# Kernel optimization log

Hardware: AMD Instinct MI355X
Metric: run time of the kernel (lower is better)

Reference implementation:

```python
import math
import jax
import jax.numpy as jnp
from jax import lax

D_MODEL = 1024
BATCH = 8
SEQ = 2048
DEPTH = 2

GRID_W = 64
CTX_LEN = 256
N_MIXERS = 2
N_MLA = (DEPTH + 1) // 2
N_HYENA = DEPTH // 2

MLA_HEADS = 16
QK_NOPE = 64
QK_ROPE = 32
QK_DIM = QK_NOPE + QK_ROPE
V_HEAD = 64
Q_LORA = 512
KV_LORA = 256
ROPE_THETA = 10000.0
Q_BLOCK = 128

HY_BANDS = 16
HY_POS_DIM = 1 + 2 * HY_BANDS
HY_FILTER_HIDDEN = 64
HY_DECAY_SLOW = math.log(100.0) / 1.5
HY_DECAY_FAST = math.log(100.0) / 0.3
HY_FILTER_INIT = 0.02

D_FF = 2816

EPS = 1e-6
F32 = jnp.float32


def rmsnorm(x, g):
    xf = x.astype(F32)
    y = xf * lax.rsqrt(jnp.mean(xf * xf, axis=-1, keepdims=True) + EPS)
    return (y * g.astype(F32)).astype(x.dtype)


def modulate(h, shift, scale):
    return h * (1 + scale) + shift


def dwconv3(x, w, b):
    xp = jnp.pad(x, ((0, 0), (1, 1), (0, 0)))
    return xp[:, :-2] * w[0] + xp[:, 1:-1] * w[1] + xp[:, 2:] * w[2] + b


def axial_rope_tables(rows):
    row = jnp.repeat(jnp.arange(rows, dtype=F32), GRID_W)
    col = jnp.tile(jnp.arange(GRID_W, dtype=F32), rows)
    half = QK_ROPE // 2
    inv_freq = ROPE_THETA ** (-jnp.arange(0, half, 2, dtype=F32) / half)
    ang_r = row[:, None] * inv_freq
    ang_c = col[:, None] * inv_freq
    ang = jnp.concatenate([ang_r, ang_r, ang_c, ang_c], axis=-1)
    return jnp.cos(ang), jnp.sin(ang)


def apply_axial_rope(x, cos, sin):
    q = QK_ROPE // 4
    xf = x.astype(F32)
    rot = jnp.concatenate([-xf[..., q:2 * q], xf[..., :q], -xf[..., 3 * q:], xf[..., 2 * q:3 * q]], axis=-1)
    return (xf * cos + rot * sin).astype(x.dtype)


def mla_queries(h, w_dq, g_q, w_uq, cos, sin):
    B, L, _ = h.shape
    cq = rmsnorm(h @ w_dq, g_q)
    q = (cq @ w_uq).reshape(B, L, MLA_HEADS, QK_DIM)
    q_nope, q_pe = q[..., :QK_NOPE], q[..., QK_NOPE:]
    if cos is not None:
        q_pe = apply_axial_rope(q_pe, cos[None, :, None, :], sin[None, :, None, :])
    return jnp.concatenate([q_nope, q_pe], axis=-1)


def mla_keys_values(h, w_dkv, g_kv, w_uk, w_uv, cos, sin):
    B, L, _ = h.shape
    kv = h @ w_dkv
    ckv = rmsnorm(kv[..., :KV_LORA], g_kv)
    k_pe = kv[..., KV_LORA:]
    if cos is not None:
        k_pe = apply_axial_rope(k_pe, cos[None], sin[None])
    k_nope = (ckv @ w_uk).reshape(B, L, MLA_HEADS, QK_NOPE)
    v = (ckv @ w_uv).reshape(B, L, MLA_HEADS, V_HEAD)
    k_pe = jnp.broadcast_to(k_pe[:, :, None, :], (B, L, MLA_HEADS, QK_ROPE))
    return jnp.concatenate([k_nope, k_pe], axis=-1), v


def block_attention(q, k, v):
    B, Lq, H, dk = q.shape
    nblk = Lq // Q_BLOCK
    scale = 1.0 / math.sqrt(dk)
    qb = q.reshape(B, nblk, Q_BLOCK, H, dk).transpose(1, 0, 2, 3, 4)

    def one_block(qblk):
        s = jnp.einsum('bqhd,bkhd->bhqk', qblk, k).astype(F32) * scale
        p = jax.nn.softmax(s, axis=-1).astype(v.dtype)
        return jnp.einsum('bhqk,bkhd->bqhd', p, v)

    o = lax.map(one_block, qb)
    return o.transpose(1, 0, 2, 3, 4).reshape(B, Lq, H * v.shape[-1])


def hyena_pos_features(L):
    t = jnp.linspace(0.0, 1.0, L, dtype=F32)
    w = 2.0 * math.pi * jnp.arange(L, dtype=F32) / L
    f = jnp.linspace(1e-4, HY_BANDS - 1, HY_BANDS, dtype=F32)
    z = jnp.concatenate([t[:, None], jnp.cos(w[:, None] * f), -jnp.sin(w[:, None] * f)], axis=-1)
    return t, z


def hyena_filters(L, f_w1, f_b1, f_freq1, f_w2, f_b2, f_freq2, f_w3, decay):
    t, z = hyena_pos_features(L)
    h = jnp.sin(f_freq1.astype(F32) * (z @ f_w1.astype(F32) + f_b1.astype(F32)))
    h = jnp.sin(f_freq2.astype(F32) * (h @ f_w2.astype(F32) + f_b2.astype(F32)))
    h = h @ f_w3.astype(F32)
    window = jnp.exp(-t[:, None] * jnp.abs(decay.astype(F32))[None, :])
    d = h.shape[1] // 2
    return h[:, :d] * window, h[:, d:] * window


def two_sided_fftconv(u, h_fwd, h_bwd):
    L = u.shape[1]
    filt = jnp.concatenate([h_fwd, jnp.zeros((1, h_fwd.shape[1]), F32), h_bwd[1:][::-1]], axis=0)
    filt_f = jnp.fft.rfft(filt, n=2 * L, axis=0)
    u_f = jnp.fft.rfft(u.astype(F32), n=2 * L, axis=1)
    y = jnp.fft.irfft(u_f * filt_f[None], n=2 * L, axis=1)[:, :L]
    return y.astype(u.dtype)


def hyena_mixer(u, w_in, b_in, conv_w, conv_b, f_w1, f_b1, f_freq1, f_w2, f_b2, f_freq2, f_w3, decay, d_bias, w_out, b_out):
    L = u.shape[1]
    z = dwconv3(u @ w_in + b_in, conv_w, conv_b)
    x1, x2, v = jnp.split(z, 3, axis=-1)
    h_fwd, h_bwd = hyena_filters(L, f_w1, f_b1, f_freq1, f_w2, f_b2, f_freq2, f_w3, decay)
    v = v * x2
    y = (two_sided_fftconv(v, h_fwd, h_bwd) + v * d_bias) * x1
    return y @ w_out + b_out


def conv_ffn(h, w_up, conv_w, conv_b, w_down):
    z = dwconv3(h @ w_up, conv_w, conv_b)
    a, g = jnp.split(z, 2, axis=-1)
    return (jax.nn.silu(g) * a) @ w_down


def setup_inputs(seed: int = 0) -> dict:
    key = jax.random.key(seed)
    ks = jax.random.split(key, 40)
    D = D_MODEL

    def nrm(i, shape, scale):
        return jax.random.normal(ks[i], shape, F32) * scale

    def gain(i, shape):
        return 1.0 + nrm(i, shape, 0.05)

    decay_base = jnp.linspace(HY_DECAY_SLOW, HY_DECAY_FAST, D, dtype=F32)
    return {
        'x': nrm(0, (BATCH, SEQ, D), 1.0),
        'c': nrm(1, (BATCH, D), 1.0),
        'ctx': nrm(2, (BATCH, CTX_LEN, D), 1.0),
        'c_ctx': nrm(3, (D,), 1.0),
        'mod_w': nrm(4, (DEPTH, D, 6 * D), D ** -0.5),
        'mod_b': nrm(5, (DEPTH, 6 * D), 0.02),
        'norm_mix_g': gain(6, (DEPTH, D)),
        'norm_ffn_g': gain(7, (DEPTH, D)),
        'mla_w_dq': nrm(8, (N_MLA, D, Q_LORA), D ** -0.5),
        'mla_g_q': gain(9, (N_MLA, Q_LORA)),
        'mla_w_uq': nrm(10, (N_MLA, Q_LORA, MLA_HEADS * QK_DIM), Q_LORA ** -0.5),
        'mla_w_dkv': nrm(11, (N_MLA, D, KV_LORA + QK_ROPE), D ** -0.5),
        'mla_g_kv': gain(12, (N_MLA, KV_LORA)),
        'mla_w_uk': nrm(13, (N_MLA, KV_LORA, MLA_HEADS * QK_NOPE), KV_LORA ** -0.5),
        'mla_w_uv': nrm(14, (N_MLA, KV_LORA, MLA_HEADS * V_HEAD), KV_LORA ** -0.5),
        'mla_w_o': nrm(15, (N_MLA, MLA_HEADS * V_HEAD, D), (MLA_HEADS * V_HEAD) ** -0.5),
        'hy_w_in': nrm(16, (N_HYENA, D, 3 * D), D ** -0.5),
        'hy_b_in': nrm(17, (N_HYENA, 3 * D), 0.02),
        'hy_conv_w': nrm(18, (N_HYENA, 3, 3 * D), 3 ** -0.5),
        'hy_conv_b': nrm(19, (N_HYENA, 3 * D), 0.02),
        'hy_f_w1': nrm(20, (N_HYENA, HY_POS_DIM, HY_FILTER_HIDDEN), HY_POS_DIM ** -0.5),
        'hy_f_b1': nrm(21, (N_HYENA, HY_FILTER_HIDDEN), 0.1),
        'hy_f_freq1': gain(22, (N_HYENA, HY_FILTER_HIDDEN)),
        'hy_f_w2': nrm(23, (N_HYENA, HY_FILTER_HIDDEN, HY_FILTER_HIDDEN), HY_FILTER_HIDDEN ** -0.5),
        'hy_f_b2': nrm(24, (N_HYENA, HY_FILTER_HIDDEN), 0.1),
        'hy_f_freq2': gain(25, (N_HYENA, HY_FILTER_HIDDEN)),
        'hy_f_w3': nrm(26, (N_HYENA, HY_FILTER_HIDDEN, 2 * D), HY_FILTER_INIT),
        'hy_decay': decay_base[None, :] * (1.0 + nrm(27, (N_HYENA, D), 0.05)),
        'hy_d_bias': nrm(28, (N_HYENA, D), 1.0),
        'hy_w_out': nrm(29, (N_HYENA, D, D), D ** -0.5),
        'hy_b_out': nrm(30, (N_HYENA, D), 0.02),
        'ffn_w_up': nrm(31, (DEPTH, D, 2 * D_FF), D ** -0.5),
        'ffn_conv_w': nrm(32, (DEPTH, 3, 2 * D_FF), 3 ** -0.5),
        'ffn_conv_b': nrm(33, (DEPTH, 2 * D_FF), 0.02),
        'ffn_w_down': nrm(34, (DEPTH, D_FF, D), D_FF ** -0.5),
        'final_g': gain(35, (D,)),
    }


def reference(x, c, ctx, c_ctx, mod_w, mod_b, norm_mix_g, norm_ffn_g,
              mla_w_dq, mla_g_q, mla_w_uq, mla_w_dkv, mla_g_kv, mla_w_uk, mla_w_uv, mla_w_o,
              hy_w_in, hy_b_in, hy_conv_w, hy_conv_b, hy_f_w1, hy_f_b1, hy_f_freq1, hy_f_w2, hy_f_b2,
              hy_f_freq2, hy_f_w3, hy_decay, hy_d_bias, hy_w_out, hy_b_out,
              ffn_w_up, ffn_conv_w, ffn_conv_b, ffn_w_down, final_g):
    L = x.shape[1]
    ROWS = L // GRID_W
    cos, sin = axial_rope_tables(ROWS)
    silu_c = jax.nn.silu(c)
    silu_cc = jax.nn.silu(c_ctx)
    h_ctx = ctx
    for i in range(DEPTH):
        last = i == DEPTH - 1
        j = i // N_MIXERS
        mod_x = silu_c @ mod_w[i] + mod_b[i]
        mod_c = silu_cc @ mod_w[i] + mod_b[i]
        sh1, sc1, g1, sh2, sc2, g2 = [m[:, None, :] for m in jnp.split(mod_x, 6, axis=-1)]
        csh1, csc1, cg1, csh2, csc2, cg2 = jnp.split(mod_c, 6, axis=-1)
        hx = modulate(rmsnorm(x, norm_mix_g[i]), sh1, sc1)
        if i % N_MIXERS == 0:
            hc = modulate(rmsnorm(h_ctx, norm_mix_g[i]), csh1, csc1)
            qx = mla_queries(hx, mla_w_dq[j], mla_g_q[j], mla_w_uq[j], cos, sin)
            kx, vx = mla_keys_values(hx, mla_w_dkv[j], mla_g_kv[j], mla_w_uk[j], mla_w_uv[j], cos, sin)
            kc, vc = mla_keys_values(hc, mla_w_dkv[j], mla_g_kv[j], mla_w_uk[j], mla_w_uv[j], None, None)
            ox = block_attention(qx, jnp.concatenate([kc, kx], axis=1), jnp.concatenate([vc, vx], axis=1))
            x = x + g1 * (ox @ mla_w_o[j])
            if not last:
                qc = mla_queries(hc, mla_w_dq[j], mla_g_q[j], mla_w_uq[j], None, None)
                oc = block_attention(qc, kc, vc)
                h_ctx = h_ctx + cg1 * (oc @ mla_w_o[j])
        else:
            hy = (hy_w_in[j], hy_b_in[j], hy_conv_w[j], hy_conv_b[j], hy_f_w1[j], hy_f_b1[j], hy_f_freq1[j],
                  hy_f_w2[j], hy_f_b2[j], hy_f_freq2[j], hy_f_w3[j], hy_decay[j], hy_d_bias[j],
                  hy_w_out[j], hy_b_out[j])
            x = x + g1 * hyena_mixer(hx, *hy)
            if not last:
                hc = modulate(rmsnorm(h_ctx, norm_mix_g[i]), csh1, csc1)
                h_ctx = h_ctx + cg1 * hyena_mixer(hc, *hy)
        ffn = (ffn_w_up[i], ffn_conv_w[i], ffn_conv_b[i], ffn_w_down[i])
        x = x + g2 * conv_ffn(modulate(rmsnorm(x, norm_ffn_g[i]), sh2, sc2), *ffn)
        if not last:
            h_ctx = h_ctx + cg2 * conv_ffn(modulate(rmsnorm(h_ctx, norm_ffn_g[i]), csh2, csc2), *ffn)
    return rmsnorm(x, final_g)
```

## Files before the change

kernel.hip:

```cpp
#include <hip/hip_runtime.h>
#include <hip/hip_cooperative_groups.h>
#include <cstdio>
namespace cg = cooperative_groups;

typedef unsigned short bf16_t;
typedef short bf16x8 __attribute__((ext_vector_type(8)));
typedef float f32x4 __attribute__((ext_vector_type(4)));
typedef float f32x16 __attribute__((ext_vector_type(16)));

#define LDS_BYTES 163840
#define HALF_LDS 81920
#define NPHASE 19

struct P {
  const float *x, *c, *ctx, *c_ctx, *mod_w, *mod_b, *norm_mix_g, *norm_ffn_g;
  const float *w_dq, *g_q, *w_uq, *w_dkv, *g_kv, *w_uk, *w_uv, *w_o;
  const float *hy_w_in, *hy_b_in, *hy_conv_w, *hy_conv_b, *f_w1, *f_b1, *f_freq1, *f_w2, *f_b2, *f_freq2, *f_w3, *hy_decay, *hy_d_bias, *hy_w_out, *hy_b_out;
  const float *ffn_w_up, *ffn_conv_w, *ffn_conv_b, *ffn_w_down, *final_g;
  float* X;
  bf16_t *wt_dq, *wt_dkv, *wt_uq, *wt_uk, *wt_uv, *wt_o, *wt_hin, *wt_hout, *wt_up0, *wt_up1, *wt_dn0, *wt_dn1;
  float *modv, *rq, *rkv, *modp;
  unsigned* bar;
  bf16_t *wt_f3, *h2bf, *X16;
  bf16_t *Rf, *kpe, *hxc, *cq, *kv, *Q, *Kn, *Vt, *act, *x1h, *vvT, *Yp;
// ... 121 lines not shown
  }
#pragma unroll
  for (int i = 0; i < 8; ++i) {
    const int idx = tid + 256 * i; const int kr = idx >> 4, c4 = idx & 15;
    const float sc = (scale && k0 + kr < K) ? scale[k0 + kr] : 1.f;
#pragma unroll
    for (int j = 0; j < 4; ++j) t16[(4 * c4 + j) * 136 + kr] = f2bf(v[i][j] * sc);
  }
  __syncthreads();
#pragma unroll
  for (int i = 0; i < 4; ++i) {
    const int idx = tid + 256 * i; const int n = idx >> 4, ch = idx & 15;
    if (n0 + n < N && k0 + ch * 8 < K) *(uint4*)(dst + (size_t)(np0 + n) * K + k0 + ch * 8) = *(const uint4*)(t16 + n * 136 + ch * 8);
  }
  __syncthreads();
}

__device__ __forceinline__ void prep_modvec(CP& p, char* smem, int it) {
  const int tid = get_tid();
  const int layer = it / 384, rem = it - layer * 384, cb = rem >> 2, ks = rem & 3;
  float* s_lds = (float*)smem;
  float* red = (float*)(smem + 12288);
  const int kbase = ks * 256;
  for (int idx = tid; idx < 9 * 256; idx += 256) {
    const int r = idx >> 8, k = idx & 255;
    const float v = r < 8 ? p.c[r * 1024 + kbase + k] : p.c_ctx[kbase + k];
    s_lds[k * 12 + r] = v / (1.f + __expf(-v));
  }
  __syncthreads();
  const int col = cb * 64 + (tid & 63), kg = tid >> 6;
  const float* W = p.mod_w + (size_t)layer * 1024 * 6144 + (size_t)kbase * 6144 + col;
  float acc[9];
#pragma unroll
  for (int r = 0; r < 9; ++r) acc[r] = 0.f;
#pragma unroll
  for (int kb = 0; kb < 4; ++kb) {
    float w[16];
#pragma unroll
    for (int u = 0; u < 16; ++u) w[u] = W[(size_t)(kg * 64 + kb * 16 + u) * 6144];
#pragma unroll
    for (int u = 0; u < 16; ++u) {
      const int k = kg * 64 + kb * 16 + u;
      const f32x4 s0 = *(const f32x4*)(s_lds + k * 12), s1 = *(const f32x4*)(s_lds + k * 12 + 4);
      const float s2 = s_lds[k * 12 + 8];
      acc[0] += s0[0] * w[u]; acc[1] += s0[1] * w[u]; acc[2] += s0[2] * w[u]; acc[3] += s0[3] * w[u];
      acc[4] += s1[0] * w[u]; acc[5] += s1[1] * w[u]; acc[6] += s1[2] * w[u]; acc[7] += s1[3] * w[u];
      acc[8] += s2 * w[u];
    }
  }
#pragma unroll
  for (int r = 0; r < 9; ++r) red[(kg * 9 + r) * 64 + (tid & 63)] = acc[r];
  __syncthreads();
  for (int o = tid; o < 9 * 64; o += 256) {
    const int r = o >> 6, cl = o & 63;
    const float sm = red[(0 * 9 + r) * 64 + cl] + red[(1 * 9 + r) * 64 + cl] + red[(2 * 9 + r) * 64 + cl] + red[(3 * 9 + r) * 64 + cl];
    p.modp[(size_t)ks * 110592 + (size_t)(layer * 9 + r) * 6144 + cb * 64 + cl] = sm;
  }
  __syncthreads();
}

__device__ __forceinline__ void prep_filter(CP& p, char* smem, int it) {
  const int tid = get_tid();
  float* z = (float*)smem;
  float* h1 = z + 8 * 33;
  float* h2 = h1 + 8 * 64;
  const int t0 = it * 8;
  for (int idx = tid; idx < 8 * 33; idx += 256) {
    const int pp = idx / 33, i = idx - pp * 33;
    const int t = t0 + pp;
    float v;
    if (i == 0) v = (float)t * (1.0f / 2047.0f);
    else {
      const int k = (i - 1) & 15;
      const float w = (6.283185307179586f * (float)t) / 2048.0f;
      const float f = 1e-4f + (float)k * ((15.0f - 1e-4f) / 15.0f);
      const float a = w * f;
      v = (i <= 16) ? __cosf(a) : -__sinf(a);
    }
    z[idx] = v;
  }
  __syncthreads();
  for (int idx = tid; idx < 8 * 64; idx += 256) {
    const int pp = idx >> 6, j = idx & 63;
    float s = p.f_b1[j];
#pragma unroll
    for (int i = 0; i < 33; ++i) s += z[pp * 33 + i] * p.f_w1[i * 64 + j];
    h1[idx] = __sinf(p.f_freq1[j] * s);
  }
  __syncthreads();
  for (int idx = tid; idx < 8 * 64; idx += 256) {
    const int pp = idx >> 6, j = idx & 63;
    float s = p.f_b2[j];
#pragma unroll 16
    for (int i = 0; i < 64; ++i) s += h1[pp * 64 + i] * p.f_w2[i * 64 + j];
    h2[idx] = __sinf(p.f_freq2[j] * s);
  }
  __syncthreads();
  for (int idx = tid; idx < 8 * 64; idx += 256) p.h2bf[(size_t)t0 * 64 + idx] = f2bf(h2[idx]);
  __syncthreads();
}

__device__ __forceinline__ void phase_prep(CP& p, char* smem) {
  const int total = 768 + 256 + 3048;
  for (int it = get_bid(); it < total; it += VGRID) {
    if (it < 768) prep_modvec(p, smem, it);
    else if (it < 1024) prep_filter(p, smem, it - 768);
    else prep_weight_tile(p, smem, it - 1024);
  }
}

__device__ __forceinline__ f32x4 ld4_bf16(const bf16_t* p) {
  const uint2 u = *(const uint2*)p;
  f32x4 r; r[0] = bf2f((bf16_t)(u.x & 0xffff)); r[1] = bf2f((bf16_t)(u.x >> 16)); r[2] = bf2f((bf16_t)(u.y & 0xffff)); r[3] = bf2f((bf16_t)(u.y >> 16));
  return r;
}
template <bool PART, bool SRC16 = false>
__device__ __forceinline__ void normmod_row2(const void* __restrict__ srcv, const float* __restrict__ g, const float* __restrict__ sh, const float* __restrict__ sc, bf16_t* __restrict__ dst, int lane, const float* __restrict__ bsh = nullptr) {
  f32x4 v[2][4]; float ss0 = 0.f, ss1 = 0.f;
#pragma unroll
  for (int i = 0; i < 4; ++i) {
    if (SRC16) { v[0][i] = ld4_bf16((const bf16_t*)srcv + lane * 4 + 256 * i); v[1][i] = ld4_bf16((const bf16_t*)srcv + 1024 + lane * 4 + 256 * i); }
    else { v[0][i] = *(const f32x4*)((const float*)srcv + lane * 4 + 256 * i); v[1][i] = *(const f32x4*)((const float*)srcv + 1024 + lane * 4 + 256 * i); }
  }
#pragma unroll
  for (int i = 0; i < 4; ++i) {
    ss0 += v[0][i][0] * v[0][i][0] + v[0][i][1] * v[0][i][1] + v[0][i][2] * v[0][i][2] + v[0][i][3] * v[0][i][3];
    ss1 += v[1][i][0] * v[1][i][0] + v[1][i][1] * v[1][i][1] + v[1][i][2] * v[1][i][2] + v[1][i][3] * v[1][i][3];
  }
  ss0 = wave_sum(ss0); ss1 = wave_sum(ss1);
  const float r0 = rsqrtf(ss0 * (1.0f / 1024.0f) + 1e-6f), r1 = rsqrtf(ss1 * (1.0f / 1024.0f) + 1e-6f);
#pragma unroll
  for (int i = 0; i < 4; ++i) {
    const int k = lane * 4 + 256 * i;
    const f32x4 g4 = *(const f32x4*)(g + k);
    f32x4 s4 = *(const f32x4*)(sh + k), c4 = *(const f32x4*)(sc + k);
    if (PART) {
#pragma unroll
      for (int q = 1; q < 4; ++q) { s4 += *(const f32x4*)(sh + (size_t)q * 110592 + k); c4 += *(const f32x4*)(sc + (size_t)q * 110592 + k); }
      s4 += *(const f32x4*)(bsh + k); c4 += *(const f32x4*)(bsh + 1024 + k);
    }
    float y[4], z[4];
#pragma unroll
    for (int j = 0; j < 4; ++j) { const float gm = g4[j] * (1.f + c4[j]); y[j] = (v[0][i][j] * r0) * gm + s4[j]; z[j] = (v[1][i][j] * r1) * gm + s4[j]; }
    uint2 u; u.x = pack2(y[0], y[1]); u.y = pack2(y[2], y[3]);
    *(uint2*)(dst + k) = u;
    u.x = pack2(z[0], z[1]); u.y = pack2(z[2], z[3]);
    *(uint2*)(dst + 1024 + k) = u;
  }
}

__device__ __forceinline__ void phase_normmod_kv(CP& p) {
  const int lane = get_tid() & 63, wv = get_tid() >> 6;
  const float* g = p.norm_mix_g;
  for (int idx = get_bid() * 256 + get_tid(); idx < 110592; idx += VGRID * 256) {
    const int lr = idx / 6144; const int n = idx - lr * 6144; const int layer = lr / 9;
    p.modv[idx] = p.modp[idx] + p.modp[110592 + idx] + p.modp[2 * 110592 + idx] + p.modp[3 * 110592 + idx] + p.mod_b[layer * 6144 + n];
  }
  for (int r = (get_bid() * 4 + wv) * 2; r < 18432; r += VGRID * 8) {
    const int b = r / 2304, pp = r - b * 2304;
    const float* src; const float* mv;
    if (pp < 256) { src = p.ctx + ((size_t)b * 256 + pp) * 1024; mv = p.modp + (size_t)8 * 6144; }
    else { src = p.x + ((size_t)b * 2048 + pp - 256) * 1024; mv = p.modp + (size_t)b * 6144; }
    normmod_row2<true>(src, g, mv, mv + 1024, p.hxc + (size_t)r * 1024, lane, p.mod_b);
  }
}
__device__ __forceinline__ void phase_normmod_x(CP& p, const float* g, int layer, int chunk) {
  const int lane = get_tid() & 63, wv = get_tid() >> 6;
  for (int r = (get_bid() * 4 + wv) * 2; r < 16384; r += VGRID * 8) {
    const int b = r >> 11;
    const float* mv = p.modv + (size_t)(layer * 9 + b) * 6144 + chunk * 1024;
    normmod_row2<false, true>(p.X16 + (size_t)r * 1024, g, mv, mv + 1024, p.hxc + (size_t)r * 1024, lane);
  }
}
__device__ __forceinline__ void phase_final_norm(CP& p) {
  const int lane = get_tid() & 63, wv = get_tid() >> 6;
  for (int r = get_bid() * 4 + wv; r < 16384; r += VGRID * 4) {
    const bf16_t* srow = p.X16 + (size_t)r * 1024;
    float* row = p.X + (size_t)r * 1024;
    f32x4 v[4]; float ss = 0.f;
#pragma unroll
    for (int i = 0; i < 4; ++i) { v[i] = ld4_bf16(srow + lane * 4 + 256 * i); ss += v[i][0] * v[i][0] + v[i][1] * v[i][1] + v[i][2] * v[i][2] + v[i][3] * v[i][3]; }
    ss = wave_sum(ss);
    const float rr = rsqrtf(ss * (1.0f / 1024.0f) + 1e-6f);
#pragma unroll
    for (int i = 0; i < 4; ++i) {
      const int k = lane * 4 + 256 * i;
      const f32x4 g4 = *(const f32x4*)(p.final_g + k);
      f32x4 o; o[0] = v[i][0] * rr * g4[0]; o[1] = v[i][1] * rr * g4[1]; o[2] = v[i][2] * rr * g4[2]; o[3] = v[i][3] * rr * g4[3];
      *(f32x4*)(row + k) = o;
    }
  }
}

__device__ __forceinline__ void phase_rowstat(CP& p) {
  const int lane = get_tid() & 63, wv = get_tid() >> 6;
  for (int r = get_bid() * 4 + wv; r < 18432; r += VGRID * 4) {
    const int b = r / 2304, pp = r - b * 2304;
    const bf16_t* kvr = p.kv + (size_t)r * 288;
    {
      const uint2 u = *(const uint2*)(kvr + lane * 4);
      const float a0 = bf2f((bf16_t)(u.x & 0xffff)), a1 = bf2f((bf16_t)(u.x >> 16)), a2 = bf2f((bf16_t)(u.y & 0xffff)), a3 = bf2f((bf16_t)(u.y >> 16));
      float ss = a0 * a0 + a1 * a1 + a2 * a2 + a3 * a3;
      ss = wave_sum(ss);
      if (lane == 0) p.rkv[r] = rsqrtf(ss * (1.0f / 256.0f) + 1e-6f);
    }
    {
      const int i = lane & 31;
      const float xv = bf2f(kvr[256 + i]);
      const float ov = __shfl_xor(xv, 8);
      float res = xv;
      if (pp >= 256) {
        const int t = pp - 256;
        const int quarter = i >> 3, idx = i & 7;
        const float pos = (quarter < 2) ? (float)(t >> 6) : (float)(t & 63);
        const float inv = exp2f(-(float)idx * (13.287712379549449f / 8.0f));
        const float ang = pos * inv;
        const float cs = __cosf(ang), sn = __sinf(ang);
        res = xv * cs + ((quarter & 1) ? ov : -ov) * sn;
      }
      if (lane < 32) p.kpe[(size_t)r * 32 + i] = f2bf(res);
    }
    if (pp >= 256) {
      const int xr = b * 2048 + pp - 256;
      const uint4 u = *(const uint4*)(p.cq + (size_t)xr * 512 + lane * 8);
      const unsigned uu[4] = {u.x, u.y, u.z, u.w};
      float ss = 0.f;
#pragma unroll
      for (int j = 0; j < 4; ++j) { const float a = bf2f((bf16_t)(uu[j] & 0xffff)), bb = bf2f((bf16_t)(uu[j] >> 16)); ss += a * a + bb * bb; }
      ss = wave_sum(ss);
      if (lane == 0) p.rq[xr] = rsqrtf(ss * (1.0f / 512.0f) + 1e-6f);
    }
  }
}

struct EpiStore {
  static constexpr int KIND = 0;
  bf16_t* out; int ld; int ostride; const float* rs;
  __device__ __forceinline__ void c4(int g, int rig, int col, f32x4 v) const {
    const size_t row = (size_t)g * ostride + rig;
    const float s = rs ? rs[row] : 1.f;
    uint2 u; u.x = pack2(v[0] * s, v[1] * s); u.y = pack2(v[2] * s, v[3] * s);
    *(uint2*)(out + row * ld + col) = u;
  }
};
struct EpiVt {
  static constexpr int KIND = 1;
  bf16_t* out; const float* rs;
  __device__ __forceinline__ void r4(int g, int rig, int col, f32x4 v) const {
    const size_t row = (size_t)g * 2304 + rig;
    const f32x4 s = *(const f32x4*)(rs + row);
    uint2 u; u.x = pack2(v[0] * s[0], v[1] * s[1]); u.y = pack2(v[2] * s[2], v[3] * s[3]);
    *(uint2*)(out + ((size_t)g * 1024 + col) * 2304 + rig) = u;
  }
};
struct EpiFilt {
  static constexpr int KIND = 1;
  bf16_t* Rf; const float* decay;
  __device__ __forceinline__ void r4(int g, int rig, int col, f32x4 v) const {
    const int c = col & 1023; const bool bwd = col >= 1024;
    const float dec = fabsf(decay[c]);
    bf16_t* rp = Rf + (size_t)c * 4096;
#pragma unroll
    for (int j = 0; j < 4; ++j) {
      const int t = rig + j;
      const float val = v[j] * __expf(-(float)t * (1.0f / 2047.0f) * dec);
      if (!bwd) rp[2048 - t] = f2bf(val);
      else if (t > 0) rp[2048 + t] = f2bf(val);
      else rp[0] = 0;
    }
  }
};
template <bool BASE_F32>
struct EpiResid {
  static constexpr int KIND = 0;
  bf16_t* X16; const void* base; const float* gate; const float* bias;
  __device__ __forceinline__ void c4(int g, int rig, int col, f32x4 v) const {
    const size_t o = ((size_t)g * 2048 + rig) * 1024 + col;
    f32x4 bs;
    if (BASE_F32) bs = *(const f32x4*)((const float*)base + o);
    else {
      const uint2 u = *(const uint2*)((const bf16_t*)base + o);
      bs[0] = bf2f((bf16_t)(u.x & 0xffff)); bs[1] = bf2f((bf16_t)(u.x >> 16)); bs[2] = bf2f((bf16_t)(u.y & 0xffff)); bs[3] = bf2f((bf16_t)(u.y >> 16));
    }
    const f32x4 gt = *(const f32x4*)(gate + (size_t)g * 6144 + col);
    f32x4 bi = {0.f, 0.f, 0.f, 0.f};
    if (bias) bi = *(const f32x4*)(bias + col);
    f32x4 r;
#pragma unroll
    for (int j = 0; j < 4; ++j) r[j] = bs[j] + gt[j] * (v[j] + bi[j]);
    uint2 w; w.x = pack2(r[0], r[1]); w.y = pack2(r[2], r[3]);
    *(uint2*)(X16 + o) = w;
  }
};
template <int MODE>
struct EpiConv {
  static constexpr int KIND = 2;
  const float* cw; const float* cb; int NC; const float* pre_bias;
  bf16_t* o0; bf16_t* o1;
  __device__ __forceinline__ int norig(int nt, int cl) const {
    if (MODE == 0) return (cl >> 6) * 2816 + nt * 64 + (cl & 63);
    if (nt < 8) return nt * 128 + cl;
    return 1024 + (cl >> 6) * 1024 + (nt - 8) * 64 + (cl & 63);
  }
  __device__ __forceinline__ void finish(const float* Z, int g, int rig0, int nt) const {
    const int tid = get_tid();
    if (MODE == 0 || nt < 8) {
      const int f = tid & 63, q = tid >> 6;
      const int p0 = 1 + 32 * q, p1 = (p0 + 32 < 127) ? p0 + 32 : 127;
      if (MODE == 0) {
        typedef float f32x2 __attribute__((ext_vector_type(2)));
        const int f2 = (tid & 31) * 2, q8 = tid >> 5;
        const int q0 = 1 + 16 * q8, q1 = (q0 + 16 < 127) ? q0 + 16 : 127;
        const int na = norig(nt, f2), ng = norig(nt, 64 + f2);
        const f32x2 a0 = *(const f32x2*)(cw + na), a1 = *(const f32x2*)(cw + NC + na), a2 = *(const f32x2*)(cw + 2 * NC + na), ab = *(const f32x2*)(cb + na);
        const f32x2 g0 = *(const f32x2*)(cw + ng), g1 = *(const f32x2*)(cw + NC + ng), g2 = *(const f32x2*)(cw + 2 * NC + ng), gb = *(const f32x2*)(cb + ng);
        f32x2 am = *(const f32x2*)(Z + (q0 - 1) * 132 + f2), ac = *(const f32x2*)(Z + q0 * 132 + f2);
        f32x2 gm = *(const f32x2*)(Z + (q0 - 1) * 132 + 64 + f2), gc = *(const f32x2*)(Z + q0 * 132 + 64 + f2);
#pragma unroll 2
        for (int pl = q0; pl < q1; ++pl) {
          const f32x2 an = *(const f32x2*)(Z + (pl + 1) * 132 + f2), gn = *(const f32x2*)(Z + (pl + 1) * 132 + 64 + f2);
          const int pos = rig0 + pl;
          if (pos < 2048) {
            const f32x2 av = a0 * am + a1 * ac + a2 * an + ab;
            const f32x2 gv = g0 * gm + g1 * gc + g2 * gn + gb;
            const float s0 = av[0] * gv[0] * __builtin_amdgcn_rcpf(1.f + __expf(-gv[0]));
            const float s1 = av[1] * gv[1] * __builtin_amdgcn_rcpf(1.f + __expf(-gv[1]));
            *(unsigned*)(o0 + ((size_t)g * 2048 + pos) * 2816 + nt * 64 + f2) = pack2(s0, s1);
          }
          am = ac; ac = an; gm = gc; gc = gn;
        }
      } else {
#pragma unroll
        for (int fh = 0; fh < 2; ++fh) {
          const int cl = fh * 64 + f;
          const int na = norig(nt, cl);
          const float a0 = cw[na], a1 = cw[NC + na], a2 = cw[2 * NC + na], ab = cb[na];
          float am = Z[(p0 - 1) * 132 + cl], ac = Z[p0 * 132 + cl];
#pragma unroll 2
          for (int pl = p0; pl < p1; ++pl) {
            const float an = Z[(pl + 1) * 132 + cl];
            const int pos = rig0 + pl;
            if (pos < 2048) o0[((size_t)g * 2048 + pos) * 1024 + nt * 128 + cl] = f2bf(a0 * am + a1 * ac + a2 * an + ab);
            am = ac; ac = an;
          }
        }
      }
    } else {
      const int pl = tid & 127, fh = tid >> 7;
      const int pos = rig0 + pl;
      if (pl >= 1 && pl <= 126 && pos < 2048) {
        const int fb = nt - 8;
#pragma unroll 2
        for (int f = fh * 32; f < fh * 32 + 32; ++f) {
          const int na = norig(nt, f), nb = norig(nt, 64 + f);
          const float va = cw[na] * Z[(pl - 1) * 132 + f] + cw[NC + na] * Z[pl * 132 + f] + cw[2 * NC + na] * Z[(pl + 1) * 132 + f] + cb[na];
          const float vb = cw[nb] * Z[(pl - 1) * 132 + 64 + f] + cw[NC + nb] * Z[pl * 132 + 64 + f] + cw[2 * NC + nb] * Z[(pl + 1) * 132 + 64 + f] + cb[nb];
          o1[(size_t)(fb * 64 + f) * 16384 + g * 2048 + pos] = f2bf(va * vb);
        }
      }
    }
  }
};

#define GLDS16(gp, lp) __builtin_amdgcn_global_load_lds((const unsigned*)(gp), (__attribute__((address_space(3))) unsigned*)(lp), 16, 0, 0)

template <bool SWAP, class Epi>
__device__ __forceinline__ void gemm_job(char* smem, const bf16_t* __restrict__ A, int lda, const bf16_t* __restrict__ Bt, int K, int N,
                                         int tpg, int a_gstride, int a_goff, int step, int halo, int grows, int MTS, int voff, int vid0, int grid, const Epi& epi) {
  const int tid = get_tid512(), lane = tid & 63, wid = tid >> 6, wr = wid >> 1, wc = wid & 1, fr = lane & 15, fq = lane >> 4;
  const int NT = (N + 255) >> 8, MT = MTS >> 1, ntiles = MT * NT, ns = K >> 6;
  const int full = MT >> 3;
  int v = vid0;
  if (v < voff) v += ((voff - v + grid - 1) / grid) * grid;
  const int swz = (fr >> 1) & 7;
  for (; v < voff + ntiles; v += grid) {
    const int w = v - voff;
    int mt, nt;
    if (w < full * 8 * NT) { const int sr = w / (8 * NT), rem = w - sr * 8 * NT; nt = rem >> 3; mt = sr * 8 + (rem & 7); }
    else { const int w2 = w - full * 8 * NT, rl = MT - full * 8; nt = w2 / rl; mt = full * 8 + (w2 - nt * rl); }
    unsigned ap[4], bp[4];
#pragma unroll
    for (int i = 0; i < 4; ++i) {
      const int r = (tid >> 3) + 64 * i;
      const int cs = tid & 7;
      const int c = ((cs ^ ((r >> 1) & 7)) << 3);
      const int sub = 2 * mt + (r >> 7);
      const int g = sub / tpg, ti = sub - g * tpg;
      int rig = ti * step - halo + (r & 127); rig = rig < 0 ? 0 : (rig > grows - 1 ? grows - 1 : rig);
      ap[i] = (unsigned)((g * a_gstride + a_goff + rig) * lda + c);
      int br = nt * 256 + r; br = br > N - 1 ? N - 1 : br;
      bp[i] = (unsigned)(br * K + c);
    }
    f32x4 acc[4][8];
#pragma unroll
    for (int m = 0; m < 4; ++m)
#pragma unroll
      for (int n = 0; n < 8; ++n) acc[m][n] = (f32x4){0.f, 0.f, 0.f, 0.f};
#pragma unroll
    for (int i = 0; i < 4; ++i) { GLDS16(A + (size_t)ap[i], smem + tid * 16 + i * 8192); GLDS16(Bt + (size_t)bp[i], smem + 32768 + tid * 16 + i * 8192); }
    for (int st = 0; st < ns; ++st) {
      asm volatile("s_waitcnt vmcnt(0)" ::: "memory");
      __builtin_amdgcn_s_barrier();
      asm volatile("" ::: "memory");
      if (st + 1 < ns) {
        char* nb = smem + ((st + 1) & 1) * 65536;
        const int ko = (st + 1) * 64;
#pragma unroll
        for (int i = 0; i < 4; ++i) { GLDS16(A + (size_t)(ap[i] + ko), nb + tid * 16 + i * 8192); GLDS16(Bt + (size_t)(bp[i] + ko), nb + 32768 + tid * 16 + i * 8192); }
      }
      const char* sa = smem + (st & 1) * 65536 + (wr * 64 + fr) * 128;
      const char* sb = smem + (st & 1) * 65536 + 32768 + (wc * 128 + fr) * 128;
      bf16x8 afA[4], afB[4], bfb[2][2];
#pragma unroll
      for (int m = 0; m < 4; ++m) afA[m] = *(const bf16x8*)(sa + m * 2048 + ((fq ^ swz) << 4));
#pragma unroll
      for (int n = 0; n < 2; ++n) bfb[0][n] = *(const bf16x8*)(sb + n * 2048 + ((fq ^ swz) << 4));
#pragma unroll
      for (int gq = 0; gq < 8; ++gq) {
        const int ks = gq >> 2, nh = gq & 3;
        if (gq < 7) {
          const int ks2 = (gq + 1) >> 2, nh2 = (gq + 1) & 3;
#pragma unroll
          for (int n = 0; n < 2; ++n) bfb[(gq + 1) & 1][n] = *(const bf16x8*)(sb + (nh2 * 2 + n) * 2048 + (((ks2 * 4 + fq) ^ swz) << 4));
        }
        if (gq == 3) {
#pragma unroll
          for (int m = 0; m < 4; ++m) afB[m] = *(const bf16x8*)(sa + m * 2048 + (((4 + fq) ^ swz) << 4));
        }
        __builtin_amdgcn_sched_barrier(0);
#pragma unroll
        for (int m = 0; m < 4; ++m)
#pragma unroll
          for (int n = 0; n < 2; ++n) {
            const bf16x8 av = ks ? afB[m] : afA[m];
            acc[m][nh * 2 + n] = SWAP ? __builtin_amdgcn_mfma_f32_16x16x32_bf16(bfb[gq & 1][n], av, acc[m][nh * 2 + n], 0, 0, 0)
                                      : __builtin_amdgcn_mfma_f32_16x16x32_bf16(av, bfb[gq & 1][n], acc[m][nh * 2 + n], 0, 0, 0);
          }
      }
    }
    __syncthreads();
    const int te = get_tid512();
    const int fr_e = te & 15, fq_e = (te & 63) >> 4, wr_e = te >> 7, wc_e = (te >> 6) & 1;
    const int sub = 2 * mt + (wr_e >> 1);
    const int g = sub / tpg, ti = sub - g * tpg;
    const int rig0 = ti * step - halo;
    const int rw = (wr_e & 1) * 64;
    if constexpr (Epi::KIND == 0) {
#pragma unroll
      for (int m = 0; m < 4; ++m) {
        const int rig = rig0 + rw + m * 16 + fr_e;
#pragma unroll
        for (int n = 0; n < 8; ++n) {
          const int col = nt * 256 + wc_e * 128 + n * 16 + fq_e * 4;
          if (col < N) epi.c4(g, rig, col, acc[m][n]);
        }
      }
    } else if constexpr (Epi::KIND == 1) {
#pragma unroll
      for (int m = 0; m < 4; ++m) {
        const int rig = rig0 + rw + m * 16 + fq_e * 4;
#pragma unroll
        for (int n = 0; n < 8; ++n) {
          const int col = nt * 256 + wc_e * 128 + n * 16 + fr_e;
          if (col < N) epi.r4(g, rig, col, acc[m][n]);
        }
      }
    } else {
      float* Z = (float*)smem + (wr_e >> 1) * (128 * 132);
#pragma unroll
      for (int h = 0; h < 2; ++h) {
        const int nt2 = nt * 2 + h;
        if (wc_e == h) {
#pragma unroll
          for (int n = 0; n < 8; ++n) {
            const int cl = n * 16 + fq_e * 4;
            f32x4 b4 = {0.f, 0.f, 0.f, 0.f};
            if (epi.pre_bias) b4 = *(const f32x4*)(epi.pre_bias + epi.norig(nt2, cl));
#pragma unroll
            for (int m = 0; m < 4; ++m) {
              const int rl = rw + m * 16 + fr_e;
              const int pos = rig0 + rl;
              const bool ok = pos >= 0 && pos < grows;
              f32x4 vv = acc[m][n] + b4;
              if (!ok) vv = (f32x4){0.f, 0.f, 0.f, 0.f};
              *(f32x4*)(Z + rl * 132 + cl) = vv;
            }
          }
        }
        __syncthreads();
        epi.finish(Z, g, rig0, nt2);
        __syncthreads();
      }
    }
    asm volatile("s_waitcnt vmcnt(0)" ::: "memory");
    __syncthreads();
  }
}

__device__ __forceinline__ void phase_attn(CP& p, char* smem, int vid0, int grid) {
  bf16_t* Ks = (bf16_t*)smem;
  bf16_t* Vs = (bf16_t*)(smem + 64 * 104 * 2);
  const int tid = get_tid(), lane = tid & 63, w = tid >> 6, r = lane & 31, hh = lane >> 5;
  const float cs = 1.4426950408889634f * 0.10206207261596577f;
  for (int it = vid0; it < 2048; it += grid) {
    const int qt = it & 15, h = (it >> 4) & 15, b = it >> 8;
    const int t = qt * 128 + w * 32 + r;
    const size_t xrow = (size_t)b * 2048 + t;
    const bf16_t* qp = p.Q + xrow * 1536 + h * 96;
    bf16x8 qf[6];
#pragma unroll
    for (int kk = 0; kk < 4; ++kk) qf[kk] = *(const bf16x8*)(qp + 16 * kk + 8 * hh);
#pragma unroll
    for (int part = 0; part < 2; ++part) {
      const bf16_t* pp = qp + 64 + 16 * part;
      const bf16x8 mine = *(const bf16x8*)(pp + 8 * hh), oth = *(const bf16x8*)(pp + 8 * (1 - hh));
      const float posf = part == 0 ? (float)(t >> 6) : (float)(t & 63);
      union { unsigned u[4]; bf16x8 v; } o;
      float res[8];
#pragma unroll
      for (int j = 0; j < 8; ++j) {
        const float inv = exp2f(-(float)j * (13.287712379549449f / 8.0f));
        const float ang = posf * inv;
        const float c = __cosf(ang), s = __sinf(ang);
        const float m = bf2f((bf16_t)mine[j]), ov = bf2f((bf16_t)oth[j]);
        res[j] = m * c + (hh ? ov : -ov) * s;
      }
#pragma unroll
      for (int j = 0; j < 4; ++j) o.u[j] = pack2(res[2 * j], res[2 * j + 1]);
      qf[4 + part] = o.v;
    }
    f32x16 oacc[2];
#pragma unroll
    for (int i = 0; i < 16; ++i) { oacc[0][i] = 0.f; oacc[1][i] = 0.f; }
    float mrun = -INFINITY, lrun = 0.f;
    const size_t kvrow0 = (size_t)b * 2304;
    const bf16_t* kn_base = p.Kn + kvrow0 * 1024 + h * 64;
    const bf16_t* kpe_base = p.kpe + kvrow0 * 32;
    const bf16_t* vt_base = p.Vt + ((size_t)(b * 16 + h) * 64) * 2304;
    uint4 rk0, rk1, rp, rv0, rv1;
    const int srow = tid >> 3, sch = tid & 7;
#define ATT_GLOAD(kt) do { \
      rk0 = *(const uint4*)(kn_base + (size_t)((kt) * 64 + srow) * 1024 + sch * 8); \
      rk1 = *(const uint4*)(kn_base + (size_t)((kt) * 64 + srow + 32) * 1024 + sch * 8); \
      rv0 = *(const uint4*)(vt_base + (size_t)srow * 2304 + (kt) * 64 + sch * 8); \
      rv1 = *(const uint4*)(vt_base + (size_t)(srow + 32) * 2304 + (kt) * 64 + sch * 8); \
      rp = *(const uint4*)(kpe_base + (size_t)((kt) * 64 + (tid >> 2)) * 32 + (tid & 3) * 8); } while (0)
    ATT_GLOAD(0);
    for (int kt = 0; kt < 36; ++kt) {
      __syncthreads();
      {
        *(uint4*)(Ks + srow * 104 + sch * 8) = rk0;
        *(uint4*)(Ks + (srow + 32) * 104 + sch * 8) = rk1;
        uint2 lo, hi;
        lo.x = rv0.x; lo.y = rv0.y; hi.x = rv0.z; hi.y = rv0.w;
        *(uint2*)(Vs + srow * 68 + sch * 8) = lo; *(uint2*)(Vs + srow * 68 + sch * 8 + 4) = hi;
        lo.x = rv1.x; lo.y = rv1.y; hi.x = rv1.z; hi.y = rv1.w;
        *(uint2*)(Vs + (srow + 32) * 68 + sch * 8) = lo; *(uint2*)(Vs + (srow + 32) * 68 + sch * 8 + 4) = hi;
      }
      *(uint4*)(Ks + (tid >> 2) * 104 + 64 + (tid & 3) * 8) = rp;
      __syncthreads();
      if (kt + 1 < 36) ATT_GLOAD(kt + 1);
      f32x16 s[2];
#pragma unroll
      for (int t2 = 0; t2 < 2; ++t2) {
#pragma unroll
        for (int i = 0; i < 16; ++i) s[t2][i] = 0.f;
#pragma unroll
        for (int kk = 0; kk < 6; ++kk) {
          const bf16x8 a = *(const bf16x8*)(Ks + (32 * t2 + r) * 104 + 16 * kk + 8 * hh);
          s[t2] = __builtin_amdgcn_mfma_f32_32x32x16_bf16(a, qf[kk], s[t2], 0, 0, 0);
        }
      }
      float mx = s[0][0];
#pragma unroll
      for (int i = 1; i < 16; ++i) mx = fmaxf(mx, s[0][i]);
#pragma unroll
      for (int i = 0; i < 16; ++i) mx = fmaxf(mx, s[1][i]);
      mx = fmaxf(mx, __shfl_xor(mx, 32));
      const float mnew = fmaxf(mrun, mx * cs);
      const float alpha = __builtin_amdgcn_exp2f(mrun - mnew);
      mrun = mnew;
      float psum = 0.f;
      bf16x8 pf[4];
#pragma unroll
      for (int t2 = 0; t2 < 2; ++t2)
#pragma unroll
        for (int hf = 0; hf < 2; ++hf) {
          union { unsigned u[4]; bf16x8 v; } cvp;
#pragma unroll
          for (int i = 0; i < 4; ++i) {
            const float p0 = __builtin_amdgcn_exp2f(s[t2][hf * 8 + 2 * i] * cs - mnew);
            const float p1 = __builtin_amdgcn_exp2f(s[t2][hf * 8 + 2 * i + 1] * cs - mnew);
            psum += p0 + p1;
            cvp.u[i] = pack2(p0, p1);
          }
          pf[t2 * 2 + hf] = cvp.v;
        }
      lrun = lrun * alpha + psum;
#pragma unroll
      for (int i = 0; i < 16; ++i) { oacc[0][i] *= alpha; oacc[1][i] *= alpha; }
#pragma unroll
      for (int dt = 0; dt < 2; ++dt)
#pragma unroll
        for (int s4 = 0; s4 < 4; ++s4) {
          const bf16_t* vp = Vs + (32 * dt + r) * 68 + 16 * s4 + 4 * hh;
          const uint2 lo = *(const uint2*)vp, hi = *(const uint2*)(vp + 8);
          union { uint4 u; bf16x8 v; } cv; cv.u.x = lo.x; cv.u.y = lo.y; cv.u.z = hi.x; cv.u.w = hi.y;
          oacc[dt] = __builtin_amdgcn_mfma_f32_32x32x16_bf16(cv.v, pf[s4], oacc[dt], 0, 0, 0);
        }
    }
    const float ltot = lrun + __shfl_xor(lrun, 32);
    const float inv = 1.f / ltot;
    bf16_t* op = p.hxc + xrow * 1024 + h * 64;
#pragma unroll
    for (int dt = 0; dt < 2; ++dt)
#pragma unroll
      for (int i4 = 0; i4 < 4; ++i4) {
        const int d = 32 * dt + 8 * i4 + 4 * hh;
        uint2 u; u.x = pack2(oacc[dt][4 * i4] * inv, oacc[dt][4 * i4 + 1] * inv); u.y = pack2(oacc[dt][4 * i4 + 2] * inv, oacc[dt][4 * i4 + 3] * inv);
        *(uint2*)(op + d) = u;
      }
  }
}

__device__ __forceinline__ void phase_hyconv(CP& p, char* smem) {
  bf16_t* cp = (bf16_t*)smem;
  bf16_t* Vl = (bf16_t*)(smem + 4 * 8256);
  const int tid = get_tid(), lane = tid & 63, w = tid >> 6, i16 = lane & 15, g4 = lane >> 4;
  const int si = (-i16) & 3;
  const int ocb = 64 * w;
  for (int c = get_bid(); c < 1024; c += VGRID) {
    __syncthreads();
#pragma unroll
    for (int i = 0; i < 2; ++i) { const int ch = tid + 256 * i; *(uint4*)(cp + ch * 8) = *(const uint4*)(p.Rf + (size_t)c * 4096 + ch * 8); }
#pragma unroll
    for (int i = 0; i < 8; ++i) {
      const int q = tid + 256 * i; const int b = q >> 8, l8 = q & 255; const int m1 = l8 >> 3, m2 = (l8 & 7) * 8;
      *(uint4*)(Vl + (8 + m1 * 8 + b) * 80 + m2) = *(const uint4*)(p.vvT + (size_t)c * 16384 + b * 2048 + l8 * 8);
    }
    if (tid < 144) {
      const int colp = tid / 9, part = tid - colp * 9;
      const int col = colp < 8 ? colp : 256 + colp;
      uint4 zz; zz.x = 0; zz.y = 0; zz.z = 0; zz.w = 0;
      *(uint4*)(Vl + col * 80 + part * 8) = zz;
    }
    __syncthreads();
#pragma unroll
    for (int s = 1; s < 4; ++s)
#pragma unroll
      for (int i = 0; i < 2; ++i) {
        const int ch = tid + 256 * i;
        unsigned e[8];
#pragma unroll
        for (int j = 0; j < 8; ++j) { const int idx = 8 * ch + s + j; e[j] = idx < 4096 ? (unsigned)cp[idx] : 0u; }
        uint4 u; u.x = e[0] | (e[1] << 16); u.y = e[2] | (e[3] << 16); u.z = e[4] | (e[5] << 16); u.w = e[6] | (e[7] << 16);
        *(uint4*)(cp + s * 4128 + 8 * ch) = u;
      }
    __syncthreads();
    const bf16_t* abase = cp + si * 4128 + (2048 - i16 - si + 8 * g4);
    f32x4 acc[4][4];
#pragma unroll
    for (int m = 0; m < 4; ++m)
#pragma unroll
      for (int n = 0; n < 4; ++n) acc[m][n] = (f32x4){0.f, 0.f, 0.f, 0.f};
    for (int dl = -31; dl <= 31; ++dl) {
      bf16x8 af[4][2];
#pragma unroll
      for (int mt = 0; mt < 4; ++mt)
#pragma unroll
        for (int kk = 0; kk < 2; ++kk) {
          const bf16_t* ap = abase - 64 * dl - 16 * mt + 32 * kk;
          const uint2 lo = *(const uint2*)ap, hi = *(const uint2*)(ap + 4);
          union { uint4 u; bf16x8 v; } cv; cv.u.x = lo.x; cv.u.y = lo.y; cv.u.z = hi.x; cv.u.w = hi.y;
          af[mt][kk] = cv.v;
        }
#pragma unroll
      for (int jt = 0; jt < 4; ++jt) {
        const int in0 = ocb + 16 * jt - 8 * dl;
        if (in0 >= -8 && in0 <= 248) {
          const bf16_t* bp = Vl + (in0 + 8 + i16) * 80 + 8 * g4;
          const bf16x8 b0 = *(const bf16x8*)bp, b1 = *(const bf16x8*)(bp + 32);
#pragma unroll
          for (int mt = 0; mt < 4; ++mt) {
            acc[mt][jt] = __builtin_amdgcn_mfma_f32_16x16x32_bf16(af[mt][0], b0, acc[mt][jt], 0, 0, 0);
            acc[mt][jt] = __builtin_amdgcn_mfma_f32_16x16x32_bf16(af[mt][1], b1, acc[mt][jt], 0, 0, 0);
          }
        }
      }
    }
    const float db = p.hy_d_bias[c];
#pragma unroll
    for (int mt = 0; mt < 4; ++mt)
#pragma unroll
      for (int jt = 0; jt < 4; ++jt) {
        const int col = ocb + 16 * jt + i16;
        const int n1 = col >> 3, b = col & 7;
        const int n2 = 16 * mt + 4 * g4;
        const uint2 vv = *(const uint2*)(Vl + (col + 8) * 80 + n2);
        const float y0 = acc[mt][jt][0] + bf2f((bf16_t)(vv.x & 0xffff)) * db;
        const float y1 = acc[mt][jt][1] + bf2f((bf16_t)(vv.x >> 16)) * db;
        const float y2 = acc[mt][jt][2] + bf2f((bf16_t)(vv.y & 0xffff)) * db;
        const float y3 = acc[mt][jt][3] + bf2f((bf16_t)(vv.y >> 16)) * db;
        uint2 u; u.x = pack2(y0, y1); u.y = pack2(y2, y3);
        *(uint2*)(p.Yp + (size_t)c * 16384 + b * 2048 + n1 * 64 + n2) = u;
      }
  }
}

__device__ __forceinline__ void phase_transmul(CP& p, char* smem) {
  bf16_t* tl = (bf16_t*)smem;
  const int tid = get_tid();
  for (int it = get_bid(); it < 4096; it += VGRID) {
    const int ct = it & 15, rt = it >> 4;
    const int c0 = ct * 64, r0 = rt * 64;
    __syncthreads();
#pragma unroll
    for (int i = 0; i < 2; ++i) {
      const int ci = tid + 256 * i; const int cc = ci >> 3, ch = ci & 7;
      const uint4 u = *(const uint4*)(p.Yp + (size_t)(c0 + cc) * 16384 + r0 + ch * 8);
      unsigned* d = (unsigned*)(tl + cc * 66 + ch * 8);
      d[0] = u.x; d[1] = u.y; d[2] = u.z; d[3] = u.w;
    }
    __syncthreads();
    const int row = tid >> 2, cq = tid & 3;
    const bf16_t* xp = p.x1h + (size_t)(r0 + row) * 1024 + c0 + cq * 16;
    const uint4 xa = *(const uint4*)xp, xb = *(const uint4*)(xp + 8);
    const unsigned xs[8] = {xa.x, xa.y, xa.z, xa.w, xb.x, xb.y, xb.z, xb.w};
    unsigned o[8];
#pragma unroll
    for (int j = 0; j < 8; ++j) {
      const float y0 = bf2f(tl[(cq * 16 + 2 * j) * 66 + row]) * bf2f((bf16_t)(xs[j] & 0xffff));
      const float y1 = bf2f(tl[(cq * 16 + 2 * j + 1) * 66 + row]) * bf2f((bf16_t)(xs[j] >> 16));
      o[j] = pack2(y0, y1);
    }
    bf16_t* op = p.hxc + (size_t)(r0 + row) * 1024 + c0 + cq * 16;
    uint4 oa; oa.x = o[0]; oa.y = o[1]; oa.z = o[2]; oa.w = o[3];
    uint4 ob; ob.x = o[4]; ob.y = o[5]; ob.z = o[6]; ob.w = o[7];
    *(uint4*)op = oa; *(uint4*)(op + 8) = ob;
  }
}

__global__ void __launch_bounds__(512, 2) mega(P p_arg) {
  __shared__ __attribute__((aligned(16))) char smem[LDS_BYTES];
  cg::grid_group grid = cg::this_grid();
  const int G = gridDim.x;
  CP* pp = (CP*)__builtin_amdgcn_kernarg_segment_ptr();
  const int ph0 = pp->ph0, ph1 = pp->ph1;
  volatile LAS unsigned* xst = (volatile LAS unsigned*)(smem + LDS_BYTES - 16);
  if (threadIdx.x == 0) { xst[0] = 0u; xst[1] = 0u; }
  __syncthreads();
  const XcdBarrier xb = xcd_barrier_post(pp->bar, xst);
  if (ph0 <= 0 && 0 < ph1) {
    asm volatile("" : "+s"(pp));
    CP& p = *pp;
    const int bid = get_rbid();
    const int vid0 = (G & 7) ? bid : ((bid & 7) * (G >> 3) + (bid >> 3));
    const int hb = get_hb();
    char* smem_h = smem + hb * HALF_LDS; (void)smem_h;
    const float* mv0 = p.modv; const float* mv1 = p.modv + (size_t)9 * 6144;
    (void)mv0; (void)mv1; (void)vid0;
    phase_prep(p, smem_h);
    if (0 + 1 < ph1) { if (ph1 > 1000) grid.sync(); else xcd_barrier(xb); }
  }
  if (ph0 <= 1 && 1 < ph1) {
    asm volatile("" : "+s"(pp));
    CP& p = *pp;
    const int bid = get_rbid();
    const int vid0 = (G & 7) ? bid : ((bid & 7) * (G >> 3) + (bid >> 3));
    const int hb = get_hb();
    char* smem_h = smem + hb * HALF_LDS; (void)smem_h;
    const float* mv0 = p.modv; const float* mv1 = p.modv + (size_t)9 * 6144;
    (void)mv0; (void)mv1; (void)vid0;
    phase_normmod_kv(p);
    if (1 + 1 < ph1) { if (ph1 > 1000) grid.sync(); else xcd_barrier(xb); }
  }
  if (ph0 <= 2 && 2 < ph1) {
    asm volatile("" : "+s"(pp));
    CP& p = *pp;
    const int bid = get_rbid();
    const int vid0 = (G & 7) ? bid : ((bid & 7) * (G >> 3) + (bid >> 3));
    const int hb = get_hb();
    char* smem_h = smem + hb * HALF_LDS; (void)smem_h;
    const float* mv0 = p.modv; const float* mv1 = p.modv + (size_t)9 * 6144;
    (void)mv0; (void)mv1; (void)vid0;
    {
        EpiStore e1{p.cq, 512, 2048, nullptr};
        gemm_job<true>(smem, p.hxc, 1024, p.wt_dq, 1024, 512, 16, 2304, 256, 128, 0, 2048, 128, 0, vid0, G, e1);
        EpiStore e2{p.kv, 288, 2304, nullptr};
        gemm_job<true>(smem, p.hxc, 1024, p.wt_dkv, 1024, 288, 18, 2304, 0, 128, 0, 2304, 144, 64 * 2, vid0, G, e2);
        EpiFilt e3{p.Rf, p.hy_decay};
        gemm_job<false>(smem, p.h2bf, 64, p.wt_f3, 64, 2048, 16, 0, 0, 128, 0, 2048, 16, 64 * 2 + 72 * 2, vid0, G, e3);
      }
    if (2 + 1 < ph1) { if (ph1 > 1000) grid.sync(); else xcd_barrier(xb); }
// ... 283 lines not shown
```

Baseline: 1.723 ms.

## Stage conv epilogue in bf16 LDS and prefetch next GEMM tile during epilogue

The conv-fused GEMM epilogue now stages accumulator tiles in LDS as bf16 in the upper half of shared memory, instead of fp32 starting at offset zero. This frees the first buffer so the first K-slice of the next tile can be loaded asynchronously while the second half of the epilogue runs. The finish routines are also vectorised to process two channels per thread with paired loads and stores. The cost is bf16 rounding of the pre-conv intermediate, which lowers precision, plus more complex control flow.

```diff
diff --git a/kernel.hip b/kernel.hip
--- a/kernel.hip
+++ b/kernel.hip
@@ -447,23 +447,28 @@
     if (nt < 8) return nt * 128 + cl;
     return 1024 + (cl >> 6) * 1024 + (nt - 8) * 64 + (cl & 63);
   }
-  __device__ __forceinline__ void finish(const float* Z, int g, int rig0, int nt) const {
+  typedef float f32x2_t __attribute__((ext_vector_type(2)));
+  static __device__ __forceinline__ f32x2_t ldz(const bf16_t* Z, int row, int col) {
+    const unsigned u = *(const unsigned*)(Z + row * 132 + col);
+    f32x2_t r; r[0] = __uint_as_float(u << 16); r[1] = __uint_as_float(u & 0xffff0000u); return r;
+  }
+  template <class F>
+  __device__ __forceinline__ void finish(const bf16_t* Z, int g, int rig0, int nt, F&& pre) const {
+    typedef f32x2_t f32x2;
     const int tid = get_tid();
     if (MODE == 0 || nt < 8) {
-      const int f = tid & 63, q = tid >> 6;
-      const int p0 = 1 + 32 * q, p1 = (p0 + 32 < 127) ? p0 + 32 : 127;
       if (MODE == 0) {
-        typedef float f32x2 __attribute__((ext_vector_type(2)));
         const int f2 = (tid & 31) * 2, q8 = tid >> 5;
         const int q0 = 1 + 16 * q8, q1 = (q0 + 16 < 127) ? q0 + 16 : 127;
         const int na = norig(nt, f2), ng = norig(nt, 64 + f2);
         const f32x2 a0 = *(const f32x2*)(cw + na), a1 = *(const f32x2*)(cw + NC + na), a2 = *(const f32x2*)(cw + 2 * NC + na), ab = *(const f32x2*)(cb + na);
         const f32x2 g0 = *(const f32x2*)(cw + ng), g1 = *(const f32x2*)(cw + NC + ng), g2 = *(const f32x2*)(cw + 2 * NC + ng), gb = *(const f32x2*)(cb + ng);
-        f32x2 am = *(const f32x2*)(Z + (q0 - 1) * 132 + f2), ac = *(const f32x2*)(Z + q0 * 132 + f2);
-        f32x2 gm = *(const f32x2*)(Z + (q0 - 1) * 132 + 64 + f2), gc = *(const f32x2*)(Z + q0 * 132 + 64 + f2);
+        pre();
+        f32x2 am = ldz(Z, q0 - 1, f2), ac = ldz(Z, q0, f2);
+        f32x2 gm = ldz(Z, q0 - 1, 64 + f2), gc = ldz(Z, q0, 64 + f2);
 #pragma unroll 2
         for (int pl = q0; pl < q1; ++pl) {
-          const f32x2 an = *(const f32x2*)(Z + (pl + 1) * 132 + f2), gn = *(const f32x2*)(Z + (pl + 1) * 132 + 64 + f2);
+          const f32x2 an = ldz(Z, pl + 1, f2), gn = ldz(Z, pl + 1, 64 + f2);
           const int pos = rig0 + pl;
           if (pos < 2048) {
             const f32x2 av = a0 * am + a1 * ac + a2 * an + ab;
@@ -475,32 +480,39 @@
           am = ac; ac = an; gm = gc; gc = gn;
         }
       } else {
-#pragma unroll
-        for (int fh = 0; fh < 2; ++fh) {
-          const int cl = fh * 64 + f;
-          const int na = norig(nt, cl);
-          const float a0 = cw[na], a1 = cw[NC + na], a2 = cw[2 * NC + na], ab = cb[na];
-          float am = Z[(p0 - 1) * 132 + cl], ac = Z[p0 * 132 + cl];
+        const int cl = (tid & 63) * 2, q = tid >> 6;
+        const int p0 = 1 + 32 * q, p1 = (p0 + 32 < 127) ? p0 + 32 : 127;
+        const int na = norig(nt, cl);
+        const f32x2 a0 = *(const f32x2*)(cw + na), a1 = *(const f32x2*)(cw + NC + na), a2 = *(const f32x2*)(cw + 2 * NC + na), ab = *(const f32x2*)(cb + na);
+        pre();
+        f32x2 am = ldz(Z, p0 - 1, cl), ac = ldz(Z, p0, cl);
 #pragma unroll 2
-          for (int pl = p0; pl < p1; ++pl) {
-            const float an = Z[(pl + 1) * 132 + cl];
-            const int pos = rig0 + pl;
-            if (pos < 2048) o0[((size_t)g * 2048 + pos) * 1024 + nt * 128 + cl] = f2bf(a0 * am + a1 * ac + a2 * an + ab);
-            am = ac; ac = an;
+        for (int pl = p0; pl < p1; ++pl) {
+          const f32x2 an = ldz(Z, pl + 1, cl);
+          const int pos = rig0 + pl;
+          if (pos < 2048) {
+            const f32x2 av = a0 * am + a1 * ac + a2 * an + ab;
+            *(unsigned*)(o0 + ((size_t)g * 2048 + pos) * 1024 + nt * 128 + cl) = pack2(av[0], av[1]);
           }
+          am = ac; ac = an;
         }
       }
     } else {
+      pre();
       const int pl = tid & 127, fh = tid >> 7;
       const int pos = rig0 + pl;
       if (pl >= 1 && pl <= 126 && pos < 2048) {
         const int fb = nt - 8;
 #pragma unroll 2
-        for (int f = fh * 32; f < fh * 32 + 32; ++f) {
+        for (int f = fh * 32; f < fh * 32 + 32; f += 2) {
           const int na = norig(nt, f), nb = norig(nt, 64 + f);
-          const float va = cw[na] * Z[(pl - 1) * 132 + f] + cw[NC + na] * Z[pl * 132 + f] + cw[2 * NC + na] * Z[(pl + 1) * 132 + f] + cb[na];
-          const float vb = cw[nb] * Z[(pl - 1) * 132 + 64 + f] + cw[NC + nb] * Z[pl * 132 + 64 + f] + cw[2 * NC + nb] * Z[(pl + 1) * 132 + 64 + f] + cb[nb];
-          o1[(size_t)(fb * 64 + f) * 16384 + g * 2048 + pos] = f2bf(va * vb);
+          const f32x2 va = *(const f32x2*)(cw + na) * ldz(Z, pl - 1, f) + *(const f32x2*)(cw + NC + na) * ldz(Z, pl, f)
+                         + *(const f32x2*)(cw + 2 * NC + na) * ldz(Z, pl + 1, f) + *(const f32x2*)(cb + na);
+          const f32x2 vb = *(const f32x2*)(cw + nb) * ldz(Z, pl - 1, 64 + f) + *(const f32x2*)(cw + NC + nb) * ldz(Z, pl, 64 + f)
+                         + *(const f32x2*)(cw + 2 * NC + nb) * ldz(Z, pl + 1, 64 + f) + *(const f32x2*)(cb + nb);
+          bf16_t* op = o1 + (size_t)(fb * 64 + f) * 16384 + g * 2048 + pos;
+          op[0] = f2bf(va[0] * vb[0]);
+          op[16384] = f2bf(va[1] * vb[1]);
         }
       }
     }
@@ -518,6 +530,7 @@
   int v = vid0;
   if (v < voff) v += ((voff - v + grid - 1) / grid) * grid;
   const int swz = (fr >> 1) & 7;
+  bool pre_issued = false;
   for (; v < voff + ntiles; v += grid) {
     const int w = v - voff;
     int mt, nt;
@@ -536,13 +549,17 @@
       int br = nt * 256 + r; br = br > N - 1 ? N - 1 : br;
       bp[i] = (unsigned)(br * K + c);
     }
+    const bool have_next = (Epi::KIND == 2) && (v + grid < voff + ntiles);
     f32x4 acc[4][8];
 #pragma unroll
     for (int m = 0; m < 4; ++m)
 #pragma unroll
       for (int n = 0; n < 8; ++n) acc[m][n] = (f32x4){0.f, 0.f, 0.f, 0.f};
-#pragma unroll
-    for (int i = 0; i < 4; ++i) { GLDS16(A + (size_t)ap[i], smem + tid * 16 + i * 8192); GLDS16(Bt + (size_t)bp[i], smem + 32768 + tid * 16 + i * 8192); }
+    if (!pre_issued) {
+#pragma unroll
+      for (int i = 0; i < 4; ++i) { GLDS16(A + (size_t)ap[i], smem + tid * 16 + i * 8192); GLDS16(Bt + (size_t)bp[i], smem + 32768 + tid * 16 + i * 8192); }
+    }
+    pre_issued = have_next;
     for (int st = 0; st < ns; ++st) {
       asm volatile("s_waitcnt vmcnt(0)" ::: "memory");
       __builtin_amdgcn_s_barrier();
@@ -611,7 +628,29 @@
         }
       }
     } else {
-      float* Z = (float*)smem + (wr_e >> 1) * (128 * 132);
+      bf16_t* Z = (bf16_t*)(smem + 65536) + (wr_e >> 1) * (128 * 132);
+      auto no_pre = []() {};
+      auto do_pre = [&]() {
+        if (have_next) {
+          const int t5 = get_tid512();
+          const int w5 = v + grid - voff;
+          int mt5, nt5;
+          if (w5 < full * 8 * NT) { const int sr = w5 / (8 * NT), rem = w5 - sr * 8 * NT; nt5 = rem >> 3; mt5 = sr * 8 + (rem & 7); }
+          else { const int w2 = w5 - full * 8 * NT, rl = MT - full * 8; nt5 = w2 / rl; mt5 = full * 8 + (w2 - nt5 * rl); }
+#pragma unroll
+          for (int i = 0; i < 4; ++i) {
+            const int r = (t5 >> 3) + 64 * i;
+            const int cs = t5 & 7;
+            const int c = ((cs ^ ((r >> 1) & 7)) << 3);
+            const int sub5 = 2 * mt5 + (r >> 7);
+            const int g5 = sub5 / tpg, ti5 = sub5 - g5 * tpg;
+            int rig = ti5 * step - halo + (r & 127); rig = rig < 0 ? 0 : (rig > grows - 1 ? grows - 1 : rig);
+            int br = nt5 * 256 + r; br = br > N - 1 ? N - 1 : br;
+            GLDS16(A + (size_t)(unsigned)((g5 * a_gstride + a_goff + rig) * lda + c), smem + t5 * 16 + i * 8192);
+            GLDS16(Bt + (size_t)(unsigned)(br * K + c), smem + 32768 + t5 * 16 + i * 8192);
+          }
+        }
+      };
 #pragma unroll
       for (int h = 0; h < 2; ++h) {
         const int nt2 = nt * 2 + h;
@@ -628,12 +667,13 @@
               const bool ok = pos >= 0 && pos < grows;
               f32x4 vv = acc[m][n] + b4;
               if (!ok) vv = (f32x4){0.f, 0.f, 0.f, 0.f};
-              *(f32x4*)(Z + rl * 132 + cl) = vv;
+              uint2 u; u.x = pack2(vv[0], vv[1]); u.y = pack2(vv[2], vv[3]);
+              *(uint2*)(Z + rl * 132 + cl) = u;
             }
           }
         }
         __syncthreads();
-        epi.finish(Z, g, rig0, nt2);
+        if (h == 0) epi.finish(Z, g, rig0, nt2, no_pre); else epi.finish(Z, g, rig0, nt2, do_pre);
         __syncthreads();
       }
     }
```

New measurement: 1.721 ms. Within noise of the previous version (-0.1%).
